# Kernel tuning notes

Hardware: AMD Instinct MI355X
Metric: run time of the kernel (lower is better)

## Reference

```python
"""Hybrid bidirectional encoder trunk (DEPTH layers, interleaved token mixers, DeepNorm post-LN).

Layer i uses token mixer (i mod 2): 0 -> LongNet-style dilated sliding-window attention
(three head groups with (window, dilation) = (128,1), (512,4), (2048,16), merged by softmax
denominators, T5 relative-position bias), 1 -> DeepSeek-V3-style multi-head latent attention
(low-rank q / kv compression, decoupled rotary key). Every layer is followed by a gated
MLP with a centred width-3 depthwise convolution between up-projection and activation.
Each sub-layer: x <- LayerNorm(alpha * x + sublayer(x)).

Inputs:  x_prompt (BATCH, SEQ, D_MODEL), x_sample (DEC_BATCH, DEC_SEQ, D_MODEL), weights.
Outputs: (y_prompt (BATCH, SEQ, D_MODEL), y_sample (DEC_BATCH, DEC_SEQ, D_MODEL)).
"""
import math
import jax
import jax.numpy as jnp
from jax import lax

D_MODEL = 1024
BATCH = 8
SEQ = 8192
DEPTH = 2
DEC_BATCH = 8
DEC_SEQ = 2048

N_MIXERS = 2
N_A_LAYERS = (DEPTH + N_MIXERS - 1) // N_MIXERS
N_B_LAYERS = DEPTH // N_MIXERS

A_WINDOWS = (128, 512, 2048)
A_DILATIONS = (1, 4, 16)
A_GROUPS = len(A_WINDOWS)
A_HEADS = 8
A_HEAD_DIM = D_MODEL // A_HEADS
A_WIDTH = A_HEADS * A_HEAD_DIM

NUM_BUCKETS = 32
MAX_DISTANCE = max(A_WINDOWS) // 2

B_HEADS = 16
Q_LORA = 384
KV_LORA = 256
QK_NOPE = 64
QK_ROPE = 32
V_HEAD = 64
ROPE_THETA = 10000.0
Q_BLOCK = 128

D_FF = 2816
CONV_W = 3

ALPHA = (2.0 * DEPTH) ** 0.25
BETA = (8.0 * DEPTH) ** -0.25

LN_EPS = 1e-5
RMS_EPS = 1e-6
NEG_INF = -1e30


def layer_norm(x, g, b):
    xf = x.astype(jnp.float32)
    mu = jnp.mean(xf, axis=-1, keepdims=True)
    xc = xf - mu
    var = jnp.mean(xc * xc, axis=-1, keepdims=True)
    return (xc * lax.rsqrt(var + LN_EPS) * g.astype(jnp.float32) + b.astype(jnp.float32)).astype(x.dtype)


def rms_norm(x, g):
    xf = x.astype(jnp.float32)
    ms = jnp.mean(xf * xf, axis=-1, keepdims=True)
    return (xf * lax.rsqrt(ms + RMS_EPS) * g.astype(jnp.float32)).astype(x.dtype)


def t5_bucket(rel):
    """Bidirectional T5 bucketing of relative distance rel = key_pos - query_pos."""
    nb = NUM_BUCKETS // 2
    max_exact = nb // 2
    ret = jnp.where(rel > 0, nb, 0)
    n = jnp.abs(rel)
    large = max_exact + (jnp.log(jnp.maximum(n, 1).astype(jnp.float32) / max_exact)
                         / math.log(MAX_DISTANCE / max_exact) * (nb - max_exact)).astype(jnp.int32)
    large = jnp.minimum(large, nb - 1)
    return ret + jnp.where(n < max_exact, n, large)


def dilated_group_attention(q, k, v, bias_tab, dilation, half):
    """One (window, dilation) head group. q,k,v: (B, S, H, C); bias_tab: (NUM_BUCKETS, H).
    Each query attends to positions at offsets dilation*j, |j| <= half. Positions are
    regrouped by residue mod dilation so strided keys become contiguous; a banded block
    pattern (block = half) then covers all needed keys.
    Returns output (B, S, H, C) and log-sum-exp of the logits (B, S, H)."""
    B, S, H, C = q.shape
    L = S // dilation
    nblk = -(-L // half)
    Lp = nblk * half

    def to_sub(t):
        t = t.reshape(B, L, dilation, H, C).transpose(0, 2, 1, 3, 4)
        return jnp.pad(t, ((0, 0), (0, 0), (0, Lp - L), (0, 0), (0, 0)))

    def neighbours(t):
        t = jnp.pad(to_sub(t), ((0, 0), (0, 0), (half, half), (0, 0), (0, 0)))
        t = t.reshape(B, dilation, nblk + 2, half, H, C)
        return jnp.concatenate([t[:, :, :-2], t[:, :, 1:-1], t[:, :, 2:]], axis=3)

    qs = to_sub(q).reshape(B, dilation, nblk, half, H, C)
    ks = neighbours(k)
    vs = neighbours(v)

    qi = jnp.arange(half)[:, None]
    kj = jnp.arange(3 * half)[None, :]
    rel = kj - half - qi
    bias = bias_tab[t5_bucket(rel * dilation)].transpose(2, 0, 1).astype(jnp.float32)
    key_pos = (jnp.arange(nblk)[:, None] - 1) * half + kj
    valid = (jnp.abs(rel) <= half)[None] & ((key_pos >= 0) & (key_pos < L))[:, None, :]

    s = jnp.einsum('brnqhc,brnkhc->brnhqk', qs, ks).astype(jnp.float32) * (C ** -0.5) + bias
    s = jnp.where(valid[:, None], s, NEG_INF)
    m = jnp.max(s, axis=-1, keepdims=True)
    p = jnp.exp(s - m)
    den = jnp.sum(p, axis=-1, keepdims=True)
    lse = (m + jnp.log(den))[..., 0]
    o = jnp.einsum('brnhqk,brnkhc->brnqhc', (p / den).astype(v.dtype), vs)

    def from_sub(t):
        t = t.reshape((B, dilation, Lp) + t.shape[4:])[:, :, :L]
        t = jnp.moveaxis(t, 1, 2)
        return t.reshape((B, S) + t.shape[3:])

    return from_sub(o), from_sub(lse.transpose(0, 1, 2, 4, 3))


def dilated_mixer(x, w_qkv, w_o, rel_bias):
    """Mixture of dilations; x: (B, S, D). One combined projection partitioned into
    (group, q/k/v, head, dim); groups merged by softmax-denominator weights."""
    B, S, _ = x.shape
    qkv = (x @ w_qkv).reshape(B, S, A_GROUPS, 3, A_HEADS, A_HEAD_DIM)
    outs, lses = [], []
    for g in range(A_GROUPS):
        dil = A_DILATIONS[g]
        half = A_WINDOWS[g] // (2 * dil)
        o, lse = dilated_group_attention(qkv[:, :, g, 0], qkv[:, :, g, 1], qkv[:, :, g, 2],
                                         rel_bias[:, g * A_HEADS:(g + 1) * A_HEADS], dil, half)
        outs.append(o)
        lses.append(lse)
    wts = jax.nn.softmax(jnp.stack(lses, axis=0), axis=0)
    o = jnp.einsum('gbsh,gbshc->bshc', wts.astype(x.dtype), jnp.stack(outs, axis=0))
    return o.reshape(B, S, A_WIDTH) @ w_o


def rope_tables(S):
    inv = 1.0 / (ROPE_THETA ** (jnp.arange(0, QK_ROPE, 2, dtype=jnp.float32) / QK_ROPE))
    ang = jnp.arange(S, dtype=jnp.float32)[:, None] * inv[None, :]
    return jnp.cos(ang), jnp.sin(ang)


def apply_rope(t, cos, sin):
    t1, t2 = jnp.split(t, 2, axis=-1)
    cos = cos.astype(t.dtype)
    sin = sin.astype(t.dtype)
    return jnp.concatenate([t1 * cos - t2 * sin, t1 * sin + t2 * cos], axis=-1)


def mla_mixer(x, w_dkv, g_q, g_kv, w_uq, w_ukv, w_o):
    """Multi-head latent attention, bidirectional, dense over all keys in 128-query blocks."""
    B, S, _ = x.shape
    c = x @ w_dkv
    cq = c[..., :Q_LORA]
    ckv = c[..., Q_LORA:Q_LORA + KV_LORA]
    kr = c[..., Q_LORA + KV_LORA:]
    q = (rms_norm(cq, g_q) @ w_uq).reshape(B, S, B_HEADS, QK_NOPE + QK_ROPE)
    kv = (rms_norm(ckv, g_kv) @ w_ukv).reshape(B, S, B_HEADS, QK_NOPE + V_HEAD)
    qn, qr = q[..., :QK_NOPE], q[..., QK_NOPE:]
    kn, v = kv[..., :QK_NOPE], kv[..., QK_NOPE:]
    cos, sin = rope_tables(S)
    qr = apply_rope(qr, cos[:, None], sin[:, None])
    kr = apply_rope(kr, cos, sin)
    scale = (QK_NOPE + QK_ROPE) ** -0.5
    nqb = S // Q_BLOCK
    qn_b = qn.reshape(B, nqb, Q_BLOCK, B_HEADS, QK_NOPE).transpose(1, 0, 2, 3, 4)
    qr_b = qr.reshape(B, nqb, Q_BLOCK, B_HEADS, QK_ROPE).transpose(1, 0, 2, 3, 4)

    def attend(blk):
        qn_i, qr_i = blk
        s = (jnp.einsum('bqhc,bkhc->bhqk', qn_i, kn)
             + jnp.einsum('bqhr,bkr->bhqk', qr_i, kr)).astype(jnp.float32) * scale
        p = jax.nn.softmax(s, axis=-1)
        return jnp.einsum('bhqk,bkhc->bqhc', p.astype(v.dtype), v)

    o = lax.map(attend, (qn_b, qr_b))
    o = o.transpose(1, 0, 2, 3, 4).reshape(B, S, B_HEADS * V_HEAD)
    return o @ w_o


def conv_ffn(x, w_in, conv_w, conv_b, w_out):
    """Gated MLP with centred depthwise width-3 conv after the up-projection."""
    h = x @ w_in
    hp = jnp.pad(h, ((0, 0), (1, 1), (0, 0)))
    h = hp[:, :-2] * conv_w[0] + hp[:, 1:-1] * conv_w[1] + hp[:, 2:] * conv_w[2] + conv_b
    a, g = jnp.split(h, 2, axis=-1)
    return (a * jax.nn.gelu(g, approximate=False)) @ w_out


def encoder(x, rel_bias, w_qkv_a, w_o_a, w_dkv_b, g_q_b, g_kv_b, w_uq_b, w_ukv_b, w_o_b,
            ffn_w_in, ffn_conv_w, ffn_conv_b, ffn_w_out, ln_g, ln_b):
    for i in range(DEPTH):
        j = i // N_MIXERS
        if i % N_MIXERS == 0:
            mix = dilated_mixer(x, w_qkv_a[j], w_o_a[j], rel_bias)
        else:
            mix = mla_mixer(x, w_dkv_b[j], g_q_b[j], g_kv_b[j], w_uq_b[j], w_ukv_b[j], w_o_b[j])
        x = layer_norm(ALPHA * x + mix, ln_g[i, 0], ln_b[i, 0])
        x = layer_norm(ALPHA * x + conv_ffn(x, ffn_w_in[i], ffn_conv_w[i], ffn_conv_b[i], ffn_w_out[i]),
                       ln_g[i, 1], ln_b[i, 1])
    return x


def setup_inputs(seed: int = 0) -> dict:
    key = jax.random.key(seed)
    ks = jax.random.split(key, 20)
    f32 = jnp.float32

    def nrm(k, shape, fan_in, gain=1.0):
        return jax.random.normal(k, shape, f32) * (gain * fan_in ** -0.5)

    x_prompt = jax.random.normal(ks[0], (BATCH, SEQ, D_MODEL), f32)
    x_sample = jax.random.normal(ks[1], (DEC_BATCH, DEC_SEQ, D_MODEL), f32)
    rel_bias = jax.random.normal(ks[2], (NUM_BUCKETS, A_GROUPS * A_HEADS), f32) * 0.5
    w_qkv_a = nrm(ks[3], (N_A_LAYERS, D_MODEL, A_GROUPS * 3 * A_HEADS * A_HEAD_DIM), D_MODEL)
    w_o_a = nrm(ks[4], (N_A_LAYERS, A_WIDTH, D_MODEL), A_WIDTH, BETA)
    w_dkv_b = nrm(ks[5], (N_B_LAYERS, D_MODEL, Q_LORA + KV_LORA + QK_ROPE), D_MODEL)
    g_q_b = 1.0 + 0.05 * jax.random.normal(ks[6], (N_B_LAYERS, Q_LORA), f32)
    g_kv_b = 1.0 + 0.05 * jax.random.normal(ks[7], (N_B_LAYERS, KV_LORA), f32)
    w_uq_b = nrm(ks[8], (N_B_LAYERS, Q_LORA, B_HEADS * (QK_NOPE + QK_ROPE)), Q_LORA)
    w_ukv_b = nrm(ks[9], (N_B_LAYERS, KV_LORA, B_HEADS * (QK_NOPE + V_HEAD)), KV_LORA)
    w_o_b = nrm(ks[10], (N_B_LAYERS, B_HEADS * V_HEAD, D_MODEL), B_HEADS * V_HEAD, BETA)
    ffn_w_in = nrm(ks[11], (DEPTH, D_MODEL, 2 * D_FF), D_MODEL)
    ffn_conv_w = nrm(ks[12], (DEPTH, CONV_W, 2 * D_FF), CONV_W)
    ffn_conv_b = 0.02 * jax.random.normal(ks[13], (DEPTH, 2 * D_FF), f32)
    ffn_w_out = nrm(ks[14], (DEPTH, D_FF, D_MODEL), D_FF, BETA)
    ln_g = 1.0 + 0.05 * jax.random.normal(ks[15], (DEPTH, 2, D_MODEL), f32)
    ln_b = 0.02 * jax.random.normal(ks[16], (DEPTH, 2, D_MODEL), f32)
    return {"x_prompt": x_prompt, "x_sample": x_sample, "rel_bias": rel_bias,
            "w_qkv_a": w_qkv_a, "w_o_a": w_o_a, "w_dkv_b": w_dkv_b, "g_q_b": g_q_b,
            "g_kv_b": g_kv_b, "w_uq_b": w_uq_b, "w_ukv_b": w_ukv_b, "w_o_b": w_o_b,
            "ffn_w_in": ffn_w_in, "ffn_conv_w": ffn_conv_w, "ffn_conv_b": ffn_conv_b,
            "ffn_w_out": ffn_w_out, "ln_g": ln_g, "ln_b": ln_b}


def reference(x_prompt, x_sample, rel_bias, w_qkv_a, w_o_a, w_dkv_b, g_q_b, g_kv_b, w_uq_b,
              w_ukv_b, w_o_b, ffn_w_in, ffn_conv_w, ffn_conv_b, ffn_w_out, ln_g, ln_b):
    y_prompt = encoder(x_prompt, rel_bias, w_qkv_a, w_o_a, w_dkv_b, g_q_b, g_kv_b, w_uq_b, w_ukv_b,
                       w_o_b, ffn_w_in, ffn_conv_w, ffn_conv_b, ffn_w_out, ln_g, ln_b)
    y_sample = encoder(x_sample, rel_bias, w_qkv_a, w_o_a, w_dkv_b, g_q_b, g_kv_b, w_uq_b, w_ukv_b,
                       w_o_b, ffn_w_in, ffn_conv_w, ffn_conv_b, ffn_w_out, ln_g, ln_b)
    return (y_prompt, y_sample)
```

## Files before the change

kernel.hip:

```cpp
#include <hip/hip_runtime.h>
#include <hip/hip_cooperative_groups.h>
#include <cstdio>
#include <cstdint>
namespace cg = cooperative_groups;

#ifndef MK_MULTI
#define MK_MULTI 0
#endif

#define LAS __attribute__((address_space(3)))
typedef unsigned short bf16_t;
typedef short bf16x8 __attribute__((ext_vector_type(8)));
typedef short s16x4 __attribute__((ext_vector_type(4)));
typedef float f32x4 __attribute__((ext_vector_type(4)));
typedef float f32x2 __attribute__((ext_vector_type(2)));
typedef float f32x16 __attribute__((ext_vector_type(16)));
typedef unsigned u32x4 __attribute__((ext_vector_type(4)));
typedef unsigned u32x2 __attribute__((ext_vector_type(2)));

constexpr int DM = 1024, TP = 65536, TS = 16384, T = TP + TS;
constexpr int NQKV = 9216, DFF = 2816, NFF = 2 * DFF;
constexpr int CW = 768, NCQ = 384, NCKV = 256, NQ = 1536, NKV = 2048;
constexpr int CHUNK = 16384, NCHUNK = 5;
constexpr float ALPHA = 1.4142135623730951f;
// ... 136 lines not shown
        voffA[i] = (unsigned)(R * lda + C) * 2u; voffB[i] = (unsigned)(Rb * K + C) * 2u; }
    const size_t kstep = (size_t)(BK * 2);
    const size_t hstepA = (size_t)HALF * lda * 2, hstepB = (size_t)HALF * K * 2;
    const size_t tstepA = 2 * hstepA, tstepB = 2 * hstepB;
    const unsigned ldsw = (unsigned)wid * 1024u;
    const int aoff = lds_byte(wr * 64 + fr, fq * 8), boff = lds_byte(wc * 32 + fr, fq * 8);
#define PG8_SA(b, h) (((b) * 2 + (h)) * HTB)
#define PG8_SB(b, h) ((4 + (b) * 2 + (h)) * HTB)
#define PG8_STAGE(bufoff, gbase, voff) do { _Pragma("unroll") for (int _i = 0; _i < 2; ++_i) \
        __builtin_amdgcn_global_load_lds((const unsigned*)((const char*)(gbase) + (voff)[_i]), (LAS unsigned*)(lds + (bufoff) + ldsw + _i * 8192), 16, 0, 0); } while (0)
#define PG8_LDA(dst, b, h) do { _Pragma("unroll") for (int m = 0; m < 4; ++m) _Pragma("unroll") for (int k = 0; k < 2; ++k) dst[m][k] = *(const LAS bf16x8*)(lds + PG8_SA(b, h) + aoff + m * 2048 + k * 1024); } while (0)
#define PG8_LDB(dst, b, h) do { _Pragma("unroll") for (int n = 0; n < 2; ++n) _Pragma("unroll") for (int k = 0; k < 2; ++k) dst[n][k] = *(const LAS bf16x8*)(lds + PG8_SB(b, h) + boff + n * 2048 + k * 1024); } while (0)
#define PG8_MMA(ai, bj, At, Bt) do { __builtin_amdgcn_s_setprio(1); _Pragma("unroll") for (int m = 0; m < 4; ++m) _Pragma("unroll") for (int n = 0; n < 2; ++n) _Pragma("unroll") for (int k = 0; k < 2; ++k) \
        acc[ai][bj][m][n] = __builtin_amdgcn_mfma_f32_16x16x32_bf16(Bt[n][k], At[m][k], acc[ai][bj][m][n], 0, 0, 0); __builtin_amdgcn_s_setprio(0); } while (0)
#define PG8_WAIT_V(n) asm volatile("s_waitcnt vmcnt(" #n ")" ::: "memory")
#define PG8_WAIT_L(n) asm volatile("s_waitcnt lgkmcnt(" #n ")" ::: "memory")
#define PG8_BAR __builtin_amdgcn_s_barrier()
#define PG8_SCHED __builtin_amdgcn_sched_barrier(0)
    Unit cur, nxt; int ui = 0;
    if (!S.next(0, cur)) return;
    f32x4 acc[2][2][4][2];
#pragma unroll
    for (int a = 0; a < 2; ++a)
#pragma unroll
        for (int b = 0; b < 2; ++b)
#pragma unroll
            for (int m = 0; m < 4; ++m)
#pragma unroll
                for (int n = 0; n < 2; ++n) acc[a][b][m][n] = (f32x4){0.f, 0.f, 0.f, 0.f};
    bf16x8 At[4][2], B0[2][2], B1[2][2];
    const char* cA = (const char*)g.A + (size_t)cur.pm * tstepA; const char* cB = (const char*)g.Bt + (size_t)cur.pn * tstepB;
    if constexpr (SP2) {
        PG8_STAGE(PG8_SB(0, 0), cB, voffB); PG8_STAGE(PG8_SB(0, 1), cB + hstepB, voffB); PG8_STAGE(PG8_SA(0, 0), cA, voffA); PG8_STAGE(PG8_SA(0, 1), cA + hstepA, voffA);
        if (wr == 1) PG8_BAR;
        PG8_WAIT_V(2); PG8_BAR;
        PG8_STAGE(PG8_SB(1, 0), cB + kstep, voffB); PG8_STAGE(PG8_SA(1, 0), cA + kstep, voffA); PG8_STAGE(PG8_SB(1, 1), cB + hstepB + kstep, voffB);
        PG8_WAIT_V(6); PG8_BAR;
    }
    for (;;) {
        const bool has_next = S.next(ui + 1, nxt);
        const char* nA = has_next ? (const char*)g.A + (size_t)nxt.pm * tstepA : cA; const char* nB = has_next ? (const char*)g.Bt + (size_t)nxt.pn * tstepB : cB;
        for (int t = 0; t < nt; t += 2) {
            const bool last = (t == nt - 2);
            const char* a1 = cA + (size_t)(t + 1) * kstep;
            const char* a2 = last ? nA : cA + (size_t)(t + 2) * kstep; const char* b2 = last ? nB : cB + (size_t)(t + 2) * kstep;
            const char* a3 = a2 + kstep; const char* b3 = b2 + kstep;
            PG8_LDB(B0, 0, 0); PG8_LDB(B1, 0, 1); PG8_SCHED; PG8_LDA(At, 0, 0); PG8_STAGE(PG8_SA(1, 1), a1 + hstepA, voffA);
            PG8_WAIT_V(8); PG8_WAIT_L(0); PG8_BAR; PG8_MMA(0, 0, At, B0); PG8_MMA(0, 1, At, B1); PG8_BAR; PG8_SCHED;
            PG8_LDA(At, 0, 1); PG8_STAGE(PG8_SB(0, 0), b2, voffB); PG8_STAGE(PG8_SB(0, 1), b2 + hstepB, voffB); PG8_STAGE(PG8_SA(0, 0), a2, voffA);
            PG8_WAIT_V(8); PG8_WAIT_L(0); PG8_BAR; PG8_MMA(1, 0, At, B0); PG8_MMA(1, 1, At, B1); PG8_BAR; PG8_SCHED;
            PG8_LDB(B0, 1, 0); PG8_LDB(B1, 1, 1); PG8_SCHED; PG8_LDA(At, 1, 0); PG8_STAGE(PG8_SA(0, 1), a2 + hstepA, voffA);
            PG8_WAIT_V(8); PG8_WAIT_L(0); PG8_BAR; PG8_MMA(0, 0, At, B0); PG8_MMA(0, 1, At, B1); PG8_BAR; PG8_SCHED;
            PG8_LDA(At, 1, 1); PG8_STAGE(PG8_SB(1, 0), b3, voffB); PG8_STAGE(PG8_SB(1, 1), b3 + hstepB, voffB); PG8_STAGE(PG8_SA(1, 0), a3, voffA);
            PG8_WAIT_V(8); PG8_WAIT_L(0); PG8_BAR; PG8_MMA(1, 0, At, B0); PG8_MMA(1, 1, At, B1); PG8_BAR; PG8_SCHED;
        }
        if constexpr (ALIGN_EPI) { if (wr == 0) PG8_BAR; }
        { int l2 = threadIdx.x; asm volatile("" : "+v"(l2)); l2 &= 63; E(acc, cur, wr, wc, l2 & 15, l2 >> 4); }
        if (!has_next) break;
#pragma unroll
        for (int a = 0; a < 2; ++a)
#pragma unroll
            for (int b = 0; b < 2; ++b)
#pragma unroll
                for (int m = 0; m < 4; ++m)
#pragma unroll
                    for (int n = 0; n < 2; ++n) acc[a][b][m][n] = (f32x4){0.f, 0.f, 0.f, 0.f};
        cur = nxt; cA = nA; cB = nB; ++ui;
        if constexpr (ALIGN_EPI) { if (wr == 1) PG8_BAR; }
    }
    PG8_WAIT_V(0);
    if constexpr (!ALIGN_EPI) { if (wr == 0) PG8_BAR; }
    PG8_BAR;
#undef PG8_SA
#undef PG8_SB
#undef PG8_STAGE
#undef PG8_LDA
#undef PG8_LDB
#undef PG8_MMA
#undef PG8_WAIT_V
#undef PG8_WAIT_L
#undef PG8_BAR
#undef PG8_SCHED
}
}

struct Params {
    const float *x_prompt, *x_sample, *rel_bias, *w_qkv_a, *w_o_a, *w_dkv_b, *g_q_b, *g_kv_b, *w_uq_b, *w_ukv_b, *w_o_b, *ffn_w_in, *ffn_conv_w, *ffn_conv_b, *ffn_w_out, *ln_g, *ln_b;
    float* out; unsigned char* ws;
    int ph_lo, ph_hi;
};

__device__ __forceinline__ int rope_perm32(int i) { const int t = i >> 4, ii = i & 15; return 8 * (ii >> 2) + 4 * t + (ii & 3); }
__device__ __forceinline__ int rowmap(int mode, int n) {
    if (mode == 1) { const int h = n / 96, w = n - h * 96; return w < 64 ? n : h * 96 + 64 + rope_perm32(w - 64); }
    if (mode == 2) { return n < 640 ? n : 640 + rope_perm32(n - 640); }
    return n;
}
__device__ __forceinline__ void transpose_item(const float* W, int K, int N, bf16_t* WT, int mode, const float* kscale, LAS float* scr, int item, int lane) {
    const int nblk = N / 32, kb = item / nblk, nb = item % nblk, k0 = 64 * kb, n0 = 32 * nb;
    const int kr = lane >> 3, c4 = (lane & 7) * 4;
#pragma unroll
    for (int i = 0; i < 8; ++i) { const int kk = kr + 8 * i; f32x4 v = *(const f32x4*)(W + (size_t)(k0 + kk) * N + n0 + c4); if (kscale) v = v * kscale[k0 + kk];
        scr[kk * 33 + c4] = v.x; scr[kk * 33 + c4 + 1] = v.y; scr[kk * 33 + c4 + 2] = v.z; scr[kk * 33 + c4 + 3] = v.w; }
    asm volatile("s_waitcnt lgkmcnt(0)" ::: "memory");
    const int c = lane & 7;
#pragma unroll
    for (int j = 0; j < 4; ++j) { const int n = (lane >> 3) + 8 * j; const LAS float* s = scr + (8 * c) * 33 + n;
        u32x4 o; o.x = cvt_pk_bf16(s[0 * 33], s[1 * 33]); o.y = cvt_pk_bf16(s[2 * 33], s[3 * 33]); o.z = cvt_pk_bf16(s[4 * 33], s[5 * 33]); o.w = cvt_pk_bf16(s[6 * 33], s[7 * 33]);
        *(u32x4*)(WT + (size_t)rowmap(mode, n0 + n) * K + k0 + 8 * c) = o; }
    asm volatile("s_waitcnt lgkmcnt(0)" ::: "memory");
}
__device__ __forceinline__ int t5_bucket(int rel) {
    const int n = rel < 0 ? -rel : rel; const int ret = rel > 0 ? 16 : 0;
    if (n < 8) return ret + n;
    int large = 8 + (int)(__log2f((float)n * 0.125f) * (8.0f / 7.0f));
    if (large > 15) large = 15;
    return ret + large;
}
__device__ __forceinline__ void rope_entry(int pos, int i, float& c, float& s) {
    const double x = -(double)i * (13.287712379549449 / 16.0);
    const double fl = __builtin_floor(x), fr = (x - fl) * 0.6931471805599453;
    double e = 1.0, term = 1.0;
#pragma unroll 1
    for (int k = 1; k < 22; ++k) { term *= fr / (double)k; e += term; }
    const long long bits = (long long)(1023 + (int)fl) << 52;
    const double inv = e * __builtin_bit_cast(double, bits);
    const double ang = (double)pos * inv;
    const double kq = __builtin_rint(ang * 0.6366197723675814);
    double r = __builtin_fma(-kq, 1.5707963267948966, ang); r = __builtin_fma(-kq, 6.123233995736766e-17, r);
    const double r2 = r * r;
    double sp = r * (1.0 + r2 * (-1.0 / 6 + r2 * (1.0 / 120 + r2 * (-1.0 / 5040 + r2 * (1.0 / 362880 + r2 * (-1.0 / 39916800 + r2 * (1.0 / 6227020800.0)))))));
    double cp = 1.0 + r2 * (-0.5 + r2 * (1.0 / 24 + r2 * (-1.0 / 720 + r2 * (1.0 / 40320 + r2 * (-1.0 / 3628800 + r2 * (1.0 / 479001600.0))))));
    const int q = (int)((long long)kq & 3);
    double sv = (q == 0) ? sp : (q == 1) ? cp : (q == 2) ? -sp : -cp;
    double cv = (q == 0) ? cp : (q == 1) ? -sp : (q == 2) ? -cp : sp;
    c = (float)cv; s = (float)sv;
}

__device__ __forceinline__ float gelu_erf(float v) {
    const float av = __builtin_fabsf(v), d = av * 0.2316418882f + 1.0f, t = __builtin_amdgcn_rcpf(d);
    float q = t * 0.5307027145f + (-0.7265760135f); q = q * t + 0.7107068705f; q = q * t + (-0.142248368f); q = q * t + 0.127414796f; q = q * t;
    const float e = __builtin_amdgcn_exp2f((v * v) * (-0.72134752044f));
    const float m = v * (q * e), r = v - m;
    return v < 0.f ? m : r;
}

__device__ __forceinline__ void ln_phase(const float* x0, const float* x1, const bf16_t* Y, float* Xo, bf16_t* XBo, const float* g, const float* b, int gw, int NGW, int lane, bool wb = true) {
    f32x4 gg[4], bb[4];
#pragma unroll
    for (int j = 0; j < 4; ++j) { gg[j] = *((const f32x4*)g + lane + 64 * j); bb[j] = *((const f32x4*)b + lane + 64 * j); }
    f32x4 cx[4]; u32x2 cy[4];
#define LN_LOAD(r, vx, vy) do { const float* src_ = (r) < TP ? x0 + (size_t)(r) * DM : x1 + (size_t)((r) - TP) * DM; \
        _Pragma("unroll") for (int j = 0; j < 4; ++j) { vx[j] = *((const f32x4*)src_ + lane + 64 * j); vy[j] = *((const u32x2*)(Y + (size_t)(r) * DM) + lane + 64 * j); } } while (0)
    f32x4 nx[4] = {}; u32x2 ny[4] = {};
    if (gw < T) LN_LOAD(gw, cx, cy);
    if (gw + NGW < T) LN_LOAD(gw + NGW, nx, ny);
    for (int r = gw; r < T; r += NGW) {
        f32x4 mx[4] = {}; u32x2 my[4] = {};
        const int rn = r + 2 * NGW;
        if (rn < T) LN_LOAD(rn, mx, my);
        f32x4 v[4]; float s = 0.f;
#pragma unroll
        for (int j = 0; j < 4; ++j) {
            const f32x4 yf = {__uint_as_float(cy[j].x << 16), __uint_as_float(cy[j].x & 0xffff0000u), __uint_as_float(cy[j].y << 16), __uint_as_float(cy[j].y & 0xffff0000u)};
            v[j] = cx[j] * ALPHA + yf; s += (v[j].x + v[j].y) + (v[j].z + v[j].w);
        }
        const float mean = wave_sum(s, lane) * (1.f / DM); float s2 = 0.f;
#pragma unroll
        for (int j = 0; j < 4; ++j) { v[j] = v[j] - mean; s2 += (v[j].x * v[j].x + v[j].y * v[j].y) + (v[j].z * v[j].z + v[j].w * v[j].w); }
        const float rstd = 1.f / sqrtf(wave_sum(s2, lane) * (1.f / DM) + LN_EPS);
#pragma unroll
        for (int j = 0; j < 4; ++j) {
            const f32x4 o = v[j] * rstd * gg[j] + bb[j];
            *((f32x4*)(Xo + (size_t)r * DM) + lane + 64 * j) = o;
            if (wb) { u32x2 w; w.x = cvt_pk_bf16(o.x, o.y); w.y = cvt_pk_bf16(o.z, o.w); *((u32x2*)(XBo + (size_t)r * DM) + lane + 64 * j) = w; }
        }
#pragma unroll
        for (int j = 0; j < 4; ++j) { cx[j] = nx[j]; cy[j] = ny[j]; nx[j] = mx[j]; ny[j] = my[j]; }
    }
#undef LN_LOAD
}

__device__ __forceinline__ s16x4 tr_read(unsigned addr) { s16x4 r; asm volatile("ds_read_b64_tr_b16 %0, %1" : "=&v"(r) : "v"(addr) : "memory"); return r; }
#define MFMA32(a, b, c) __builtin_amdgcn_mfma_f32_32x32x16_bf16(a, b, c, 0, 0, 0)
__device__ __forceinline__ float xhalf_max(float v) { auto rr = __builtin_amdgcn_permlane32_swap(__float_as_uint(v), __float_as_uint(v), false, false); return fmaxf(__uint_as_float(rr[0]), __uint_as_float(rr[1])); }
__device__ __forceinline__ float xhalf_sum(float v) { auto rr = __builtin_amdgcn_permlane32_swap(__float_as_uint(v), __float_as_uint(v), false, false); return __uint_as_float(rr[0]) + __uint_as_float(rr[1]); }
__device__ __forceinline__ float max3(float a, float b, float c) { float r; asm("v_max3_f32 %0, %1, %2, %3" : "=v"(r) : "v"(a), "v"(b), "v"(c)); return r; }
__device__ __forceinline__ bf16x8 pack_p(const f32x16& p, int j2) {
    u32x4 w; w.x = cvt_pk_bf16(p[8 * j2 + 0], p[8 * j2 + 1]); w.y = cvt_pk_bf16(p[8 * j2 + 2], p[8 * j2 + 3]); w.z = cvt_pk_bf16(p[8 * j2 + 4], p[8 * j2 + 5]); w.w = cvt_pk_bf16(p[8 * j2 + 6], p[8 * j2 + 7]);
    return __builtin_bit_cast(bf16x8, w);
}
__device__ __forceinline__ void pv_tile(f32x16& o, unsigned vaddr, const bf16x8 (&pb)[4]) {
    s16x4 lo[4], hi[4];
#pragma unroll
    for (int k = 0; k < 4; ++k) { lo[k] = tr_read(vaddr + (16 * k) * 64); hi[k] = tr_read(vaddr + (16 * k + 8) * 64); }
    asm volatile("s_waitcnt lgkmcnt(0)" ::: "memory"); __builtin_amdgcn_sched_barrier(0);
#pragma unroll
    for (int k = 0; k < 4; ++k) { const bf16x8 a = (bf16x8){lo[k][0], lo[k][1], lo[k][2], lo[k][3], hi[k][0], hi[k][1], hi[k][2], hi[k][3]}; o = MFMA32(a, pb[k], o); }
}

__device__ __forceinline__ void pv_issue(unsigned vaddr, s16x4 (&lo)[4], s16x4 (&hi)[4]) {
#pragma unroll
    for (int k = 0; k < 4; ++k) { lo[k] = tr_read(vaddr + (16 * k) * 64); hi[k] = tr_read(vaddr + (16 * k + 8) * 64); }
}
__device__ __forceinline__ void pv_mma(f32x16& o, const s16x4 (&lo)[4], const s16x4 (&hi)[4], const bf16x8 (&pb)[4]) {
#pragma unroll
    for (int k = 0; k < 4; ++k) { const bf16x8 a = (bf16x8){lo[k][0], lo[k][1], lo[k][2], lo[k][3], hi[k][0], hi[k][1], hi[k][2], hi[k][3]}; o = MFMA32(a, pb[k], o); }
}
#define MLA_COMPUTE(cur) { \
            const LAS unsigned char* Kb = lds + cur * KBUF; \
            f32x16 s0 = {}, s1 = {}; \
            _Pragma("unroll") \
            for (int ks = 0; ks < 6; ++ks) { \
                const bf16x8 a0 = *(const LAS bf16x8*)(Kb + r32 * 208 + ks * 32 + hi * 16), a1 = *(const LAS bf16x8*)(Kb + (32 + r32) * 208 + ks * 32 + hi * 16); \
                s0 = MFMA32(a0, qf[ks], s0); s1 = MFMA32(a1, qf[ks], s1); \
            } \
            const unsigned va = trb + cur * VBUF; \
            s16x4 vl0[4], vh0[4]; \
            pv_issue(va, vl0, vh0);    \
            float pa = max3(s0[0], s0[1], s0[2]), pc = max3(s1[0], s1[1], s1[2]); \
            _Pragma("unroll") \
            for (int r = 3; r < 15; r += 2) { pa = max3(pa, s0[r], s0[r + 1]); pc = max3(pc, s1[r], s1[r + 1]); } \
            float pmax = max3(pa, pc, fmaxf(s0[15], s1[15])); \
            pmax = xhalf_max(pmax); \
              \
            if (__any(pmax - m > (slow ? 8.f : 64.f)) || (j == 0 && __any(pmax < -32.f))) { \
                const float mn = (j == 0) ? pmax : fmaxf(m, pmax), alpha = (j == 0) ? 1.f : __builtin_amdgcn_exp2f(m - mn); \
                m = mn; l *= alpha; slow = true; \
            _Pragma("unroll") \
                for (int r = 0; r < 16; ++r) { o0[r] *= alpha; o1[r] *= alpha; } \
            } \
            if (slow) { \
            _Pragma("unroll") \
                for (int r = 0; r < 16; ++r) { s0[r] -= m; s1[r] -= m; } \
            } \
            f32x2 ps2 = {0.f, 0.f}; \
            _Pragma("unroll") \
            for (int r = 0; r < 16; ++r) { s0[r] = __builtin_amdgcn_exp2f(s0[r]); s1[r] = __builtin_amdgcn_exp2f(s1[r]); } \
            _Pragma("unroll") \
            for (int r = 0; r < 16; r += 2) { ps2 += (f32x2){s0[r], s0[r + 1]}; ps2 += (f32x2){s1[r], s1[r + 1]}; } \
            l += ps2.x + ps2.y; \
            bf16x8 pb[4]; \
            pb[0] = pack_p(s0, 0); pb[1] = pack_p(s0, 1); pb[2] = pack_p(s1, 0); pb[3] = pack_p(s1, 1); \
            asm volatile("s_waitcnt lgkmcnt(0)" ::: "memory"); __builtin_amdgcn_sched_barrier(0); \
            pv_mma(o0, vl0, vh0, pb); pv_tile(o1, va + 4096, pb); \
            }
__device__ __forceinline__ void attn_mla_phase(LAS unsigned char* lds, const bf16_t* QB, const bf16_t* KV, const bf16_t* KRR, bf16_t* O, int G, int bx) {
    constexpr int KBUF = 64 * 208, VBUF = 8192, VOFF = 2 * KBUF;
    int tid_ = threadIdx.x; asm volatile("" : "+v"(tid_));
    const int tid = tid_, wid = __builtin_amdgcn_readfirstlane(tid >> 6), lane = tid & 63, r32 = lane & 31, hi = lane >> 5;
    const bool xs = (G % 8) == 0;
    const int nslots = xs ? G / 8 : G, slot = xs ? bx / 8 : bx, xcd = xs ? bx % 8 : 0, npx = xs ? 16 : 128;
    const int nent = npx * 40;
    const int skey = tid >> 3, sch = tid & 7, rkey = tid >> 2, rch = tid & 3;
    const int kdst = skey * 208 + sch * 16, rdst = rkey * 208 + 128 + rch * 16, vdst = (sch >> 2) * 4096 + skey * 64 + (sch & 3) * 16;
    const unsigned trb = (unsigned)(size_t)(lds + VOFF) + (unsigned)((4 * hi + ((lane & 15) >> 2)) * 64 + 32 * ((lane >> 4) & 1) + 8 * (lane & 3));
#define MLA_DEC(LI, P) int P##pair, P##qb, P##base, P##S; \
        if ((LI) < npx * 32) { P##pair = xs ? ((LI) >> 5) * 8 + xcd : ((LI) >> 5); P##qb = (LI) & 31; P##base = (P##pair >> 4) * 8192; P##S = 8192; } \
        else { const int l2_ = (LI) - npx * 32; P##pair = xs ? (l2_ >> 3) * 8 + xcd : (l2_ >> 3); P##qb = l2_ & 7; P##base = TP + (P##pair >> 4) * 2048; P##S = 2048; } \
        const int P##h = P##pair & 15; \
        const size_t P##qrow = (size_t)P##base + P##qb * 256 + wid * 32 + r32; \
        const bf16_t* P##qsrc = QB + P##qrow * NQ + P##h * 96 + hi * 8; \
        const bf16_t* P##kn = KV + (size_t)(P##base + skey) * NKV + P##h * 128 + sch * 8; \
        const bf16_t* P##kr = KRR + (size_t)(P##base + rkey) * 32 + rch * 8
    int li = slot;
    if (li >= nent) return;
    bf16x8 qf[6]; bf16x8 ska, sva, sra = {}, skb, svb, srb = {};
    {
        MLA_DEC(li, f_);
#pragma unroll
        for (int ks = 0; ks < 6; ++ks) qf[ks] = *(const bf16x8*)(f_qsrc + ks * 16);
        ska = *(const bf16x8*)f_kn; sva = *(const bf16x8*)(f_kn + 64); if (tid < 256) sra = *(const bf16x8*)f_kr;
        *(LAS bf16x8*)(lds + kdst) = ska; *(LAS bf16x8*)(lds + VOFF + vdst) = sva; if (tid < 256) *(LAS bf16x8*)(lds + rdst) = sra;
        ska = *(const bf16x8*)(f_kn + (size_t)64 * NKV); sva = *(const bf16x8*)(f_kn + (size_t)64 * NKV + 64); if (tid < 256) sra = *(const bf16x8*)(f_kr + 64 * 32);
    }
    __syncthreads();
    for (;;) {
        MLA_DEC(li, c_);
        const int lin = li + nslots; const bool hasn = lin < nent;
        MLA_DEC(hasn ? lin : li, n_);
        const int h = c_h; const size_t qrow = c_qrow;
        f32x16 o0 = {}, o1 = {}; float m = 0.f, l = 0.f; bool slow = false;
        const int NT = c_S / 64;
        const bf16_t* kn_src = c_kn; const bf16_t* kr_src = c_kr;
#define MLA_STEP(cur, SKL, SVL, SRL, SKW, SVW, SRW) { \
            { const bool own_ = j + 2 < NT; const size_t off = (size_t)(own_ ? j + 2 : j + 2 - NT) * 64; const bf16_t* kn_ = own_ ? kn_src : n_kn; const bf16_t* kr_ = own_ ? kr_src : n_kr; \
              SKL = *(const bf16x8*)(kn_ + off * NKV); SVL = *(const bf16x8*)(kn_ + off * NKV + 64); if (tid < 256) SRL = *(const bf16x8*)(kr_ + off * 32); } \
            MLA_COMPUTE(cur) \
            *(LAS bf16x8*)(lds + ((cur) ^ 1) * KBUF + kdst) = SKW; *(LAS bf16x8*)(lds + VOFF + ((cur) ^ 1) * VBUF + vdst) = SVW; if (tid < 256) *(LAS bf16x8*)(lds + ((cur) ^ 1) * KBUF + rdst) = SRW; \
            __syncthreads(); ++j; }
        for (int j = 0; j < NT;) {
            MLA_STEP(0, skb, svb, srb, ska, sva, sra)
            MLA_STEP(1, ska, sva, sra, skb, svb, srb)
        }
#undef MLA_STEP
        if (hasn) {
#pragma unroll
            for (int ks = 0; ks < 6; ++ks) qf[ks] = *(const bf16x8*)(n_qsrc + ks * 16);
        }
        l = xhalf_sum(l);
        const float inv = 1.f / l;
        bf16_t* orow = O + qrow * DM + h * 64 + 4 * hi;
#pragma unroll
        for (int g4 = 0; g4 < 4; ++g4) {
            u32x2 w0, w1;
            w0.x = cvt_pk_bf16(o0[4 * g4] * inv, o0[4 * g4 + 1] * inv); w0.y = cvt_pk_bf16(o0[4 * g4 + 2] * inv, o0[4 * g4 + 3] * inv);
            w1.x = cvt_pk_bf16(o1[4 * g4] * inv, o1[4 * g4 + 1] * inv); w1.y = cvt_pk_bf16(o1[4 * g4 + 2] * inv, o1[4 * g4 + 3] * inv);
            *(u32x2*)(orow + 8 * g4) = w0; *(u32x2*)(orow + 32 + 8 * g4) = w1;
        }
        if (!hasn) break;
        li = lin;
    }
#undef MLA_DEC
}

#undef MLA_COMPUTE
__device__ __forceinline__ void attn_dil_phase(LAS unsigned char* lds, const bf16_t* QKV, const float* BT, bf16_t* OG, float* LSE, int nseq, int log2S, int G, int bx) {
    constexpr int KBUF = 64 * 272, VBUF = 16384, VOFF = 2 * KBUF, TOFF = VOFF + 2 * VBUF;
    int tid_ = threadIdx.x; asm volatile("" : "+v"(tid_));
    const int tid = tid_, wid = __builtin_amdgcn_readfirstlane(tid >> 6), lane = tid & 63, r32 = lane & 31, hi = lane >> 5;
    const int S = 1 << log2S, nqb = S >> 8, nunits = nseq * 24 * nqb;
    const int key0 = tid >> 4, ch0 = tid & 15;
    const int kdst = key0 * 272 + ch0 * 16, vdst = (ch0 >> 2) * 4096 + key0 * 64 + (ch0 & 3) * 16;
    const unsigned trb = (unsigned)(size_t)(lds + VOFF) + (unsigned)((4 * hi + ((lane & 15) >> 2)) * 64 + 32 * ((lane >> 4) & 1) + 8 * (lane & 3));
    LAS float* tab = (LAS float*)(lds + TOFF);
#define DIL_DEC(uu, P) const int P##qb = (uu) % nqb; int P##rest = (uu) / nqb; const int P##h = P##rest & 7; P##rest >>= 3; const int P##g = P##rest % 3, P##seq = P##rest / 3; \
        const int P##f0 = P##qb * 256, P##rowbase = P##seq << log2S, P##tlo = (P##f0 == 0) ? 1 : 0; \
        const bf16_t* P##qsrc = QKV + ((size_t)P##rowbase + P##f0 + wid * 32 + r32) * NQKV + P##g * 3072 + P##h * 128 + hi * 8; \
        const bf16_t* P##ksrc = QKV + (long)(P##rowbase + P##f0 - 64 + key0) * NQKV + P##g * 3072 + 1024 + P##h * 128 + ch0 * 8; \
        const float* P##tsrc = BT + (P##g * 8 + P##h) * 384 + (tid < 384 ? tid : 0)
#define DIL_TILE(src, t) do { const bf16_t* p_ = (src) + (size_t)((t) * 64) * NQKV; k0r = *(const bf16x8*)p_; v0r = *(const bf16x8*)(p_ + 1024); k1r = *(const bf16x8*)(p_ + (size_t)32 * NQKV); v1r = *(const bf16x8*)(p_ + (size_t)32 * NQKV + 1024); } while (0)
    bf16x8 qn[8] = {}, k0r = {}, k1r = {}, v0r = {}, v1r = {}; float tabv = 0.f;
    if (bx < nunits) {
        DIL_DEC(bx, a_);
#pragma unroll
        for (int ks = 0; ks < 8; ++ks) qn[ks] = *(const bf16x8*)(a_qsrc + ks * 16);
        DIL_TILE(a_ksrc, a_tlo); tabv = *a_tsrc;
    }
    for (int u = bx; u < nunits; u += G) {
        DIL_DEC(u, c_);
        const int h = c_h, g = c_g, f0 = c_f0, rowbase = c_rowbase, tlo = c_tlo;
        const int sh = 2 * g, log2L = log2S - sh;
        bf16x8 qf[8];
#pragma unroll
        for (int ks = 0; ks < 8; ++ks) qf[ks] = qn[ks];
        if (tid < 384) tab[tid] = tabv;
        f32x16 o[4] = {}; float m = -1e30f, l = 0.f;
        const int thi = (f0 + 256 >= S) ? 4 : 5;
        const int wt0 = wid >> 1, myblk = (f0 + 32 * wid) >> log2L;
        const bf16_t* ksrc = c_ksrc;
        const int tbase = 128 - 32 * wid - r32 + 4 * hi;
        *(LAS bf16x8*)(lds + kdst) = k0r; *(LAS bf16x8*)(lds + kdst + 32 * 272) = k1r; *(LAS bf16x8*)(lds + VOFF + vdst) = v0r; *(LAS bf16x8*)(lds + VOFF + vdst + 32 * 64) = v1r;
        const int un = u + G; const bool hasn = un < nunits;
        DIL_DEC(hasn ? un : u, n_);
        if (hasn) {
#pragma unroll
            for (int ks = 0; ks < 8; ++ks) qn[ks] = *(const bf16x8*)(n_qsrc + ks * 16);
            tabv = *n_tsrc;
        }
        __syncthreads();
        for (int t = tlo; t <= thi; ++t) {
            const int cur = (t - tlo) & 1;
            if (t < thi) DIL_TILE(ksrc, t + 1); else if (hasn) DIL_TILE(n_ksrc, n_tlo);
            const int fk0 = f0 - 64 + 64 * t;
            if (t >= wt0 && t <= wt0 + 2 && (fk0 >> log2L) == myblk) {
                const LAS unsigned char* Kb = lds + cur * KBUF;
                f32x16 s0 = {}, s1 = {};
#pragma unroll
                for (int ks = 0; ks < 8; ++ks) {
                    const bf16x8 a0 = *(const LAS bf16x8*)(Kb + r32 * 272 + ks * 32 + hi * 16), a1 = *(const LAS bf16x8*)(Kb + (32 + r32) * 272 + ks * 32 + hi * 16);
                    s0 = MFMA32(a0, qf[ks], s0); s1 = MFMA32(a1, qf[ks], s1);
                }
                const LAS float* tb = tab + tbase + 64 * t;
#pragma unroll
                for (int r = 0; r < 16; ++r) { s0[r] += tb[(r & 3) + 8 * (r >> 2)]; s1[r] += tb[32 + (r & 3) + 8 * (r >> 2)]; }
                float pmax = s0[0];
#pragma unroll
                for (int r = 1; r < 16; ++r) pmax = fmaxf(pmax, s0[r]);
#pragma unroll
                for (int r = 0; r < 16; ++r) pmax = fmaxf(pmax, s1[r]);
                pmax = xhalf_max(pmax);
                if (__any(pmax > m + 8.f)) {
                    const float mn = fmaxf(m, pmax), alpha = __builtin_amdgcn_exp2f(m - mn);
                    m = mn; l *= alpha;
#pragma unroll
                    for (int d = 0; d < 4; ++d)
#pragma unroll
                        for (int r = 0; r < 16; ++r) o[d][r] *= alpha;
                }
                float ps = 0.f;
#pragma unroll
                for (int r = 0; r < 16; ++r) { s0[r] = __builtin_amdgcn_exp2f(s0[r] - m); s1[r] = __builtin_amdgcn_exp2f(s1[r] - m); ps += s0[r] + s1[r]; }
                l += ps;
                bf16x8 pb[4];
                pb[0] = pack_p(s0, 0); pb[1] = pack_p(s0, 1); pb[2] = pack_p(s1, 0); pb[3] = pack_p(s1, 1);
                const unsigned va = trb + cur * VBUF;
                pv_tile(o[0], va, pb); pv_tile(o[1], va + 4096, pb); pv_tile(o[2], va + 8192, pb); pv_tile(o[3], va + 12288, pb);
            }
            if (t < thi) {
                const int nb = cur ^ 1;
                *(LAS bf16x8*)(lds + nb * KBUF + kdst) = k0r; *(LAS bf16x8*)(lds + nb * KBUF + kdst + 32 * 272) = k1r;
                *(LAS bf16x8*)(lds + VOFF + nb * VBUF + vdst) = v0r; *(LAS bf16x8*)(lds + VOFF + nb * VBUF + vdst + 32 * 64) = v1r;
            }
            __syncthreads();
        }
        l = xhalf_sum(l);
        const float inv = 1.f / l;
        const int f = f0 + wid * 32 + r32, stok = ((f & ((1 << log2L) - 1)) << sh) + (f >> log2L);
        const size_t orow = (size_t)rowbase + stok;
        bf16_t* op = OG + ((size_t)g * CHUNK + orow) * DM + h * 128 + 4 * hi;
#pragma unroll
        for (int d = 0; d < 4; ++d)
#pragma unroll
            for (int g4 = 0; g4 < 4; ++g4) {
                u32x2 w; w.x = cvt_pk_bf16(o[d][4 * g4] * inv, o[d][4 * g4 + 1] * inv); w.y = cvt_pk_bf16(o[d][4 * g4 + 2] * inv, o[d][4 * g4 + 3] * inv);
                *(u32x2*)(op + 32 * d + 8 * g4) = w;
            }
        if (hi == 0) LSE[((size_t)g * CHUNK + orow) * 8 + h] = m + __log2f(l);
    }
}
#undef DIL_DEC
#undef DIL_TILE

#define XB_TMO      128
#define XB_XCNT(j)  (256  + 64 * (j))
#define XB_XSUB(j)  (1280 + 64 * (j))
#define XB_XGEN(j)  (2304 + 64 * (j))
#define XB_TOP      3328
#define XB_TOPGEN   3392
#define XCD_BAR_WORDS 3456
#define XB_SPIN_CAP (1u << 18)

__device__ __forceinline__ unsigned xb_ld(unsigned* p)              { return __hip_atomic_load(p, __ATOMIC_RELAXED, __HIP_MEMORY_SCOPE_AGENT); }
__device__ __forceinline__ unsigned xb_add(unsigned* p, unsigned v) { return __hip_atomic_fetch_add(p, v, __ATOMIC_RELAXED, __HIP_MEMORY_SCOPE_AGENT); }
__device__ __forceinline__ unsigned xb_xcc_id() { return (unsigned)__builtin_amdgcn_s_getreg((3 << 11) | 20) & 0xFu; }
#define XB_SPIN(cond, bar) do { unsigned _sp = 0; while (cond) { __builtin_amdgcn_s_sleep(1); \
    if ((++_sp & 255u) == 0u) { if (xb_ld(&(bar)[XB_TMO])) break; if (_sp > XB_SPIN_CAP) { atomicAdd(&(bar)[XB_TMO], 1u); break; } } } } while (0)

struct XcdBarrier {
    unsigned* bar; unsigned x;
    volatile LAS unsigned* st;
};

__device__ __forceinline__ XcdBarrier xcd_barrier_post(unsigned* bar, volatile LAS unsigned* st) {
    XcdBarrier b; b.bar = bar; b.x = xb_xcc_id(); b.st = st;
    if (threadIdx.x == 0) (void)xb_add(&bar[XB_XCNT(b.x)], 1u);
    return b;
}
__device__ __forceinline__ void xcd_barrier_complete(unsigned* bar, unsigned x, unsigned& nloc, unsigned& nx) {
    const unsigned G = gridDim.x * gridDim.y * gridDim.z;
    unsigned sum, cnt, mine, sp = 0u;
    for (;;) {
        sum = 0u; cnt = 0u; mine = 0u;
#pragma unroll
        for (unsigned j = 0; j < 16; ++j) { const unsigned c = xb_ld(&bar[XB_XCNT(j)]); sum += c; cnt += (c > 0u) ? 1u : 0u; mine = (j == x) ? c : mine; }
        if (sum == G) break;
        __builtin_amdgcn_s_sleep(1);
        if ((++sp & 255u) == 0u) { if (xb_ld(&bar[XB_TMO])) break; if (sp > XB_SPIN_CAP) { atomicAdd(&bar[XB_TMO], 1u); break; } }
    }
    nloc = mine > 0u ? mine : 1u; nx = cnt > 0u ? cnt : 1u;
}

__device__ __forceinline__ void xcd_barrier(const XcdBarrier& b) {
    asm volatile("s_waitcnt vmcnt(0)" ::: "memory");
    __syncthreads();
    if (threadIdx.x == 0) {
        unsigned* bar = b.bar;
        __builtin_amdgcn_s_waitcnt(0);
        unsigned nloc = b.st[0], nx = b.st[1];
// ... 287 lines not shown
```

Measured before the change: 10.68 ms.

## Skip MLA row-max on fast path with overflow-triggered recompute; shorten LN prefetch

In the MLA attention inner loop, the per-tile row-max reduction and rescale check now run only on the first tile or after the slow path has been entered. Otherwise exponentials are taken directly, and an overflow check on the row sum triggers recomputing QK scores with proper max subtraction. This removes the max3/permlane reduction from the common path, at the cost of occasionally recomputing the QK MFMAs. Separately, the LayerNorm phase prefetches one row ahead instead of two, which lowers register pressure but gives less latency hiding.

```diff
diff --git a/kernel.hip b/kernel.hip
--- a/kernel.hip
+++ b/kernel.hip
@@ -312,13 +312,11 @@
     f32x4 cx[4]; u32x2 cy[4];
 #define LN_LOAD(r, vx, vy) do { const float* src_ = (r) < TP ? x0 + (size_t)(r) * DM : x1 + (size_t)((r) - TP) * DM; \
         _Pragma("unroll") for (int j = 0; j < 4; ++j) { vx[j] = *((const f32x4*)src_ + lane + 64 * j); vy[j] = *((const u32x2*)(Y + (size_t)(r) * DM) + lane + 64 * j); } } while (0)
-    f32x4 nx[4] = {}; u32x2 ny[4] = {};
     if (gw < T) LN_LOAD(gw, cx, cy);
-    if (gw + NGW < T) LN_LOAD(gw + NGW, nx, ny);
     for (int r = gw; r < T; r += NGW) {
-        f32x4 mx[4] = {}; u32x2 my[4] = {};
-        const int rn = r + 2 * NGW;
-        if (rn < T) LN_LOAD(rn, mx, my);
+        f32x4 nx[4] = {}; u32x2 ny[4] = {};
+        const int rn = r + NGW;
+        if (rn < T) LN_LOAD(rn, nx, ny);
         f32x4 v[4]; float s = 0.f;
 #pragma unroll
         for (int j = 0; j < 4; ++j) {
@@ -336,7 +334,7 @@
             if (wb) { u32x2 w; w.x = cvt_pk_bf16(o.x, o.y); w.y = cvt_pk_bf16(o.z, o.w); *((u32x2*)(XBo + (size_t)r * DM) + lane + 64 * j) = w; }
         }
 #pragma unroll
-        for (int j = 0; j < 4; ++j) { cx[j] = nx[j]; cy[j] = ny[j]; nx[j] = mx[j]; ny[j] = my[j]; }
+        for (int j = 0; j < 4; ++j) { cx[j] = nx[j]; cy[j] = ny[j]; }
     }
 #undef LN_LOAD
 }
@@ -367,39 +365,55 @@
 #pragma unroll
     for (int k = 0; k < 4; ++k) { const bf16x8 a = (bf16x8){lo[k][0], lo[k][1], lo[k][2], lo[k][3], hi[k][0], hi[k][1], hi[k][2], hi[k][3]}; o = MFMA32(a, pb[k], o); }
 }
-#define MLA_COMPUTE(cur) { \
-            const LAS unsigned char* Kb = lds + cur * KBUF; \
-            f32x16 s0 = {}, s1 = {}; \
+#define MLA_QK_(cur) { const LAS unsigned char* Kb_ = lds + cur * KBUF; s0 = (f32x16){}; s1 = (f32x16){}; \
             _Pragma("unroll") \
             for (int ks = 0; ks < 6; ++ks) { \
-                const bf16x8 a0 = *(const LAS bf16x8*)(Kb + r32 * 208 + ks * 32 + hi * 16), a1 = *(const LAS bf16x8*)(Kb + (32 + r32) * 208 + ks * 32 + hi * 16); \
+                const bf16x8 a0 = *(const LAS bf16x8*)(Kb_ + r32 * 208 + ks * 32 + hi * 16), a1 = *(const LAS bf16x8*)(Kb_ + (32 + r32) * 208 + ks * 32 + hi * 16); \
                 s0 = MFMA32(a0, qf[ks], s0); s1 = MFMA32(a1, qf[ks], s1); \
-            } \
-            const unsigned va = trb + cur * VBUF; \
-            s16x4 vl0[4], vh0[4]; \
-            pv_issue(va, vl0, vh0);    \
+            } }
+#define MLA_ROWMAX_() \
             float pa = max3(s0[0], s0[1], s0[2]), pc = max3(s1[0], s1[1], s1[2]); \
             _Pragma("unroll") \
             for (int r = 3; r < 15; r += 2) { pa = max3(pa, s0[r], s0[r + 1]); pc = max3(pc, s1[r], s1[r + 1]); } \
             float pmax = max3(pa, pc, fmaxf(s0[15], s1[15])); \
-            pmax = xhalf_max(pmax); \
-              \
-            if (__any(pmax - m > (slow ? 8.f : 64.f)) || (j == 0 && __any(pmax < -32.f))) { \
-                const float mn = (j == 0) ? pmax : fmaxf(m, pmax), alpha = (j == 0) ? 1.f : __builtin_amdgcn_exp2f(m - mn); \
-                m = mn; l *= alpha; slow = true; \
-            _Pragma("unroll") \
-                for (int r = 0; r < 16; ++r) { o0[r] *= alpha; o1[r] *= alpha; } \
-            } \
-            if (slow) { \
-            _Pragma("unroll") \
-                for (int r = 0; r < 16; ++r) { s0[r] -= m; s1[r] -= m; } \
-            } \
+            pmax = xhalf_max(pmax)
+#define MLA_EXPSUM_() { \
             f32x2 ps2 = {0.f, 0.f}; \
             _Pragma("unroll") \
             for (int r = 0; r < 16; ++r) { s0[r] = __builtin_amdgcn_exp2f(s0[r]); s1[r] = __builtin_amdgcn_exp2f(s1[r]); } \
             _Pragma("unroll") \
             for (int r = 0; r < 16; r += 2) { ps2 += (f32x2){s0[r], s0[r + 1]}; ps2 += (f32x2){s1[r], s1[r + 1]}; } \
-            l += ps2.x + ps2.y; \
+            ps = ps2.x + ps2.y; }
+#define MLA_COMPUTE(cur) { \
+            f32x16 s0, s1; float ps; \
+            MLA_QK_(cur) \
+            const unsigned va = trb + cur * VBUF; \
+            s16x4 vl0[4], vh0[4]; \
+            pv_issue(va, vl0, vh0);    \
+            if (slow || j == 0) { \
+                MLA_ROWMAX_(); \
+                if (__any(pmax - m > (slow ? 8.f : 64.f)) || (j == 0 && __any(pmax < -32.f))) { \
+                    const float mn = (j == 0) ? pmax : fmaxf(m, pmax), alpha = (j == 0) ? 1.f : __builtin_amdgcn_exp2f(m - mn); \
+                    m = mn; l *= alpha; slow = true; \
+                    _Pragma("unroll") \
+                    for (int r = 0; r < 16; ++r) { o0[r] *= alpha; o1[r] *= alpha; } \
+                } \
+                if (slow) { \
+                    _Pragma("unroll") \
+                    for (int r = 0; r < 16; ++r) { s0[r] -= m; s1[r] -= m; } \
+                } \
+            } \
+            MLA_EXPSUM_() \
+            if (!slow && __any(!(ps < 1e30f))) {     \
+                MLA_QK_(cur) \
+                MLA_ROWMAX_(); \
+                const float mn = fmaxf(m, pmax), alpha = __builtin_amdgcn_exp2f(m - mn); \
+                m = mn; l *= alpha; slow = true; \
+                _Pragma("unroll") \
+                for (int r = 0; r < 16; ++r) { o0[r] *= alpha; o1[r] *= alpha; s0[r] -= m; s1[r] -= m; } \
+                MLA_EXPSUM_() \
+            } \
+            l += ps; \
             bf16x8 pb[4]; \
             pb[0] = pack_p(s0, 0); pb[1] = pack_p(s0, 1); pb[2] = pack_p(s1, 0); pb[3] = pack_p(s1, 1); \
             asm volatile("s_waitcnt lgkmcnt(0)" ::: "memory"); __builtin_amdgcn_sched_barrier(0); \
@@ -475,6 +489,9 @@
 }
 
 #undef MLA_COMPUTE
+#undef MLA_QK_
+#undef MLA_ROWMAX_
+#undef MLA_EXPSUM_
 __device__ __forceinline__ void attn_dil_phase(LAS unsigned char* lds, const bf16_t* QKV, const float* BT, bf16_t* OG, float* LSE, int nseq, int log2S, int G, int bx) {
     constexpr int KBUF = 64 * 272, VBUF = 16384, VOFF = 2 * KBUF, TOFF = VOFF + 2 * VBUF;
     int tid_ = threadIdx.x; asm volatile("" : "+v"(tid_));
```

After: 10.44 ms. 2.2% less time.
